# Kernel tuning notes

Measured on AMD Instinct MI355X. Metric: run time of the kernel, lower is better.

The kernel has to match this reference:

```python
"""Hybrid parallel-branch decoder layer (Griffin-style gated merge of three mixers).

Inputs:
  x         (BATCH, SEQ, D_MODEL) float32 residual stream
  mem       (BATCH, MEM_LEN, D_MODEL) float32 fixed memory tokens
  positions (BATCH, SEQ) int32 absolute positions (rotary phase)
  per-layer parameters stacked along a leading DEPTH axis
Output:
  (BATCH, SEQ, D_MODEL) float32 residual stream after DEPTH layers.

Each layer: h = RMSNorm(x); one combined input projection of h feeds
  A) chunked causal gMLP spatial gating (chunks of 128, masked 128x128 per group)
  B) DeepSeek-style multi-head latent attention (low-rank q / kv, decoupled rotary key)
  C) 4-head cross-attention into the memory tokens
Each branch output is multiplied by a SiLU gate path of its own width, projected to
D_MODEL, merged with per-channel sigmoid gates computed from h, passed through one
output projection, RMSNorm-ed again (sandwich norm) and added to the residual.
"""
import jax, jax.numpy as jnp
from jax import lax
import numpy as np

D_MODEL = 2048
BATCH = 1
SEQ = 8192
DEPTH = 1

EPS = 1e-6
MEM_LEN = 256

CHUNK = 128
A_GROUP_DIM = 128
A_GROUPS = D_MODEL // A_GROUP_DIM
A_WIDTH = A_GROUPS * A_GROUP_DIM

QK_NOPE = 128
QK_ROPE = 64
V_DIM = 128
MLA_HEADS = D_MODEL // V_DIM
Q_LORA = 512
KV_LORA = 512
MLA_WIDTH = MLA_HEADS * V_DIM
QK_DIM = QK_NOPE + QK_ROPE
ROPE_THETA = 10000.0
Q_BLOCK = 128

MEM_HEADS = 4
MEM_HEAD_DIM = D_MODEL // MEM_HEADS
MEM_WIDTH = MEM_HEADS * MEM_HEAD_DIM

N_BRANCH = 3
BRANCH_WIDTH = D_MODEL

IN_SIZES = (A_WIDTH, A_WIDTH, A_WIDTH,
            Q_LORA, KV_LORA, QK_ROPE, MLA_WIDTH,
            MEM_WIDTH, MEM_WIDTH)
IN_TOTAL = int(sum(IN_SIZES))
IN_SPLITS = [int(o) for o in np.cumsum(IN_SIZES)[:-1]]


def rmsnorm(x, g):
    xf = x.astype(jnp.float32)
    xf = xf * lax.rsqrt(jnp.mean(xf * xf, axis=-1, keepdims=True) + EPS)
    return xf.astype(x.dtype) * g


def layernorm(x, g, b):
    xf = x.astype(jnp.float32)
    mu = jnp.mean(xf, axis=-1, keepdims=True)
    var = jnp.mean(jnp.square(xf - mu), axis=-1, keepdims=True)
    return ((xf - mu) * lax.rsqrt(var + EPS)).astype(x.dtype) * g + b


def rope_tables(positions):
    inv_freq = 1.0 / (ROPE_THETA ** (jnp.arange(0, QK_ROPE, 2, dtype=jnp.float32) / QK_ROPE))
    ang = positions.astype(jnp.float32)[..., None] * inv_freq
    return jnp.cos(ang), jnp.sin(ang)


def apply_rope(t, cos, sin):
    t1, t2 = jnp.split(t, 2, axis=-1)
    cos = cos.astype(t.dtype)
    sin = sin.astype(t.dtype)
    return jnp.concatenate([t1 * cos - t2 * sin, t2 * cos + t1 * sin], axis=-1)


def chunked_spatial_gating(u_raw, v_raw, ln_g, ln_b, w_s, b_s):
    B, S, _ = u_raw.shape
    u = jax.nn.gelu(u_raw)
    v = layernorm(jax.nn.gelu(v_raw), ln_g, ln_b)
    vc = v.reshape(B, S // CHUNK, CHUNK, A_GROUPS, A_GROUP_DIM)
    causal = jnp.tril(jnp.ones((CHUNK, CHUNK), dtype=w_s.dtype))
    ws = w_s * causal[None]
    sv = jnp.einsum('gts,bcsgd->bctgd', ws, vc) + b_s.T[None, None, :, :, None]
    return u * sv.reshape(B, S, A_WIDTH)


def latent_attention(c_q, c_kv, k_rope, cos, sin, q_norm_g, w_uq, kv_norm_g, w_ukv):
    B, S, _ = c_q.shape
    q = (rmsnorm(c_q, q_norm_g) @ w_uq).reshape(B, S, MLA_HEADS, QK_DIM)
    q_nope, q_pe = jnp.split(q, [QK_NOPE], axis=-1)
    q_pe = apply_rope(q_pe, cos[:, :, None, :], sin[:, :, None, :])
    q = jnp.concatenate([q_nope, q_pe], axis=-1)

    kv = (rmsnorm(c_kv, kv_norm_g) @ w_ukv).reshape(B, S, MLA_HEADS, QK_NOPE + V_DIM)
    k_nope, v = jnp.split(kv, [QK_NOPE], axis=-1)
    k_pe = apply_rope(k_rope, cos, sin)
    k_pe = jnp.broadcast_to(k_pe[:, :, None, :], (B, S, MLA_HEADS, QK_ROPE))
    k = jnp.concatenate([k_nope, k_pe], axis=-1)

    qh = q.transpose(0, 2, 1, 3)
    kh = k.transpose(0, 2, 1, 3)
    vh = v.transpose(0, 2, 1, 3)
    n_blk = S // Q_BLOCK
    q_blocks = qh.reshape(B, MLA_HEADS, n_blk, Q_BLOCK, QK_DIM).transpose(2, 0, 1, 3, 4)
    scale = QK_DIM ** -0.5
    key_pos = jnp.arange(S)

    def one_block(args):
        qi, bi = args
        s = jnp.einsum('bhqd,bhkd->bhqk', qi, kh).astype(jnp.float32) * scale
        q_pos = bi * Q_BLOCK + jnp.arange(Q_BLOCK)
        mask = key_pos[None, :] <= q_pos[:, None]
        s = jnp.where(mask[None, None], s, -1e30)
        p = jax.nn.softmax(s, axis=-1).astype(vh.dtype)
        return jnp.einsum('bhqk,bhkd->bhqd', p, vh)

    o = lax.map(one_block, (q_blocks, jnp.arange(n_blk)))
    return o.transpose(1, 0, 3, 2, 4).reshape(B, S, MLA_WIDTH)


def memory_attention(q_m, mem, mem_norm_g, w_mem_kv):
    B, S, _ = q_m.shape
    kv = rmsnorm(mem, mem_norm_g) @ w_mem_kv
    k_m, v_m = jnp.split(kv.reshape(B, MEM_LEN, 2, MEM_HEADS, MEM_HEAD_DIM), 2, axis=2)
    k_m, v_m = k_m[:, :, 0], v_m[:, :, 0]
    q = q_m.reshape(B, S, MEM_HEADS, MEM_HEAD_DIM)
    s = jnp.einsum('bshd,bmhd->bhsm', q, k_m).astype(jnp.float32) * (MEM_HEAD_DIM ** -0.5)
    p = jax.nn.softmax(s, axis=-1).astype(v_m.dtype)
    return jnp.einsum('bhsm,bmhd->bshd', p, v_m).reshape(B, S, MEM_WIDTH)


def hybrid_layer(x, mem, cos, sin, g_pre, w_in, a_ln_g, a_ln_b, a_w_s, a_b_s,
                 q_norm_g, w_uq, kv_norm_g, w_ukv, mem_norm_g, w_mem_kv,
                 w_gate, b_gate, w_branch, w_out, g_post):
    B, S, D = x.shape
    h = rmsnorm(x, g_pre)
    proj = h @ w_in
    u, v, z_a, c_q, c_kv, k_rope, z_b, q_m, z_m = jnp.split(proj, IN_SPLITS, axis=-1)

    y_a = chunked_spatial_gating(u, v, a_ln_g, a_ln_b, a_w_s, a_b_s) * jax.nn.silu(z_a)
    y_b = latent_attention(c_q, c_kv, k_rope, cos, sin, q_norm_g, w_uq, kv_norm_g, w_ukv) * jax.nn.silu(z_b)
    y_m = memory_attention(q_m, mem, mem_norm_g, w_mem_kv) * jax.nn.silu(z_m)

    y = jnp.stack([y_a, y_b, y_m], axis=2)
    p = jnp.einsum('bsnc,ncd->bsnd', y, w_branch)
    gates = jax.nn.sigmoid(h @ w_gate + b_gate).reshape(B, S, N_BRANCH, D)
    merged = jnp.sum(gates * p, axis=2)
    out = merged @ w_out
    return x + rmsnorm(out, g_post)


def setup_inputs(seed: int = 0) -> dict:
    key = jax.random.key(seed)
    ks = jax.random.split(key, 24)
    f32 = jnp.float32
    L, D = DEPTH, D_MODEL

    def w(k, shape, fan_in):
        return jax.random.normal(k, shape, f32) * (fan_in ** -0.5)

    def gain(k, shape):
        return 1.0 + 0.02 * jax.random.normal(k, shape, f32)

    def bias(k, shape):
        return 0.01 * jax.random.normal(k, shape, f32)

    return {
        "x": jax.random.normal(ks[0], (BATCH, SEQ, D), f32),
        "mem": jax.random.normal(ks[1], (BATCH, MEM_LEN, D), f32),
        "positions": jnp.broadcast_to(jnp.arange(SEQ, dtype=jnp.int32)[None], (BATCH, SEQ)),
        "g_pre": gain(ks[2], (L, D)),
        "w_in": w(ks[3], (L, D, IN_TOTAL), D),
        "a_ln_g": gain(ks[4], (L, A_WIDTH)),
        "a_ln_b": bias(ks[5], (L, A_WIDTH)),
        "a_w_s": w(ks[6], (L, A_GROUPS, CHUNK, CHUNK), CHUNK),
        "a_b_s": gain(ks[7], (L, A_GROUPS, CHUNK)),
        "q_norm_g": gain(ks[8], (L, Q_LORA)),
        "w_uq": w(ks[9], (L, Q_LORA, MLA_HEADS * QK_DIM), Q_LORA),
        "kv_norm_g": gain(ks[10], (L, KV_LORA)),
        "w_ukv": w(ks[11], (L, KV_LORA, MLA_HEADS * (QK_NOPE + V_DIM)), KV_LORA),
        "mem_norm_g": gain(ks[12], (L, D)),
        "w_mem_kv": w(ks[13], (L, D, 2 * MEM_WIDTH), D),
        "w_gate": w(ks[14], (L, D, N_BRANCH * D), D),
        "b_gate": bias(ks[15], (L, N_BRANCH * D)),
        "w_branch": w(ks[16], (L, N_BRANCH, BRANCH_WIDTH, D), BRANCH_WIDTH),
        "w_out": w(ks[17], (L, D, D), D),
        "g_post": gain(ks[18], (L, D)),
    }


def reference(x, mem, positions, g_pre, w_in, a_ln_g, a_ln_b, a_w_s, a_b_s,
              q_norm_g, w_uq, kv_norm_g, w_ukv, mem_norm_g, w_mem_kv,
              w_gate, b_gate, w_branch, w_out, g_post):
    cos, sin = rope_tables(positions)
    for l in range(DEPTH):
        x = hybrid_layer(x, mem, cos, sin, g_pre[l], w_in[l], a_ln_g[l], a_ln_b[l],
                         a_w_s[l], a_b_s[l], q_norm_g[l], w_uq[l], kv_norm_g[l], w_ukv[l],
                         mem_norm_g[l], w_mem_kv[l], w_gate[l], b_gate[l], w_branch[l],
                         w_out[l], g_post[l])
    return x
```

## Files before the change

kernel.hip:

```cpp
#include <hip/hip_runtime.h>
#include <hip/hip_cooperative_groups.h>
#include <cstdio>
#include <cstdint>
namespace cg = cooperative_groups;

#ifndef MK_SINGLE
#define MK_SINGLE 1
#endif

#define LAS __attribute__((address_space(3)))
typedef unsigned short bf16_t;
typedef short bf16x8 __attribute__((ext_vector_type(8)));
typedef short s16x4 __attribute__((ext_vector_type(4)));
typedef float f32x4 __attribute__((ext_vector_type(4)));
typedef float f32x2 __attribute__((ext_vector_type(2)));
typedef float f32x16 __attribute__((ext_vector_type(16)));
typedef unsigned u32x4 __attribute__((ext_vector_type(4)));
typedef unsigned u32x2 __attribute__((ext_vector_type(2)));

constexpr int S = 8192, D = 2048, ML = 256, NH = 16, DQK = 192, DV = 128;
constexpr int IN_TOTAL = 13376, NT_IN = 77;
constexpr float EPS = 1e-6f, LOG2E = 1.4426950408889634f;
constexpr float QSCALE = 0.07216878364870322f * 1.4426950408889634f;
constexpr float MSCALE = 0.04419417382415922f * 1.4426950408889634f;
constexpr int NTHREADS = 512, NWAVES = 8;
constexpr int RING_BYTES = 131072, XCH_OFF = RING_BYTES, BARST_OFF = XCH_OFF + 8192, LDS_BYTES = 147456;
constexpr size_t CTL_ZERO_BYTES = 16384;

constexpr size_t MiB = 1u << 20;
constexpr size_t WS_CS = 1 * MiB;
constexpr size_t WS_VST = 3 * MiB;
constexpr size_t WS_CQST = 5 * MiB;
constexpr size_t WS_CKVST = 5 * MiB + 256 * 1024;
constexpr size_t WS_VMR = 5 * MiB + 512 * 1024;
constexpr size_t WS_OST = 6 * MiB;
constexpr size_t WS_WSM = 7 * MiB;
constexpr size_t WS_KR = 8 * MiB;
constexpr size_t WS_KMH = 9 * MiB;
constexpr size_t WS_VMT = 10 * MiB;
constexpr size_t WS_WUQ = 11 * MiB;
constexpr size_t WS_WUKV = 14 * MiB;
constexpr size_t WS_WIN = 18 * MiB;
constexpr size_t WS_WMEM = 95 * MiB;
constexpr size_t WS_H = 111 * MiB;
constexpr size_t WS_MEMN = 143 * MiB;
constexpr size_t WS_UG = 144 * MiB;
constexpr size_t WS_VG = 176 * MiB;
constexpr size_t WS_ZA = 208 * MiB;
constexpr size_t WS_CQ = 240 * MiB;
constexpr size_t WS_CKV = 248 * MiB;
constexpr size_t WS_QMH = 256 * MiB;
constexpr size_t WS_G = 288 * MiB;
constexpr size_t WS_VB = 384 * MiB;
constexpr size_t WS_QB = 18 * MiB;
constexpr size_t WS_KB = 66 * MiB;
constexpr size_t WS_P = 114 * MiB;
constexpr size_t WS_WBR = 240 * MiB;
constexpr size_t WS_WOUT = 264 * MiB;
constexpr size_t WS_MP = 18 * MiB;
constexpr size_t WS_MERGED = 82 * MiB;
constexpr size_t WS_END = 416 * MiB;

typedef __bf16 bf16x2_t __attribute__((ext_vector_type(2)));
__device__ __forceinline__ unsigned cvt_pk_bf16(float lo, float hi) { const f32x2 v = {lo, hi}; const bf16x2_t b = __builtin_convertvector(v, bf16x2_t); return __builtin_bit_cast(unsigned, b); }
__device__ __forceinline__ float bf_lo(unsigned w) { return __uint_as_float(w << 16); }
__device__ __forceinline__ float bf_hi(unsigned w) { return __uint_as_float(w & 0xffff0000u); }
__device__ __forceinline__ u32x4 pack8(const float* v) { u32x4 w; w.x = cvt_pk_bf16(v[0], v[1]); w.y = cvt_pk_bf16(v[2], v[3]); w.z = cvt_pk_bf16(v[4], v[5]); w.w = cvt_pk_bf16(v[6], v[7]); return w; }
__device__ __forceinline__ void unpack8(u32x4 w, float* v) { v[0] = bf_lo(w.x); v[1] = bf_hi(w.x); v[2] = bf_lo(w.y); v[3] = bf_hi(w.y); v[4] = bf_lo(w.z); v[5] = bf_hi(w.z); v[6] = bf_lo(w.w); v[7] = bf_hi(w.w); }
__device__ __forceinline__ float fast_rcp(float x) { return __builtin_amdgcn_rcpf(x); }
__device__ __forceinline__ float fast_exp2(float x) { return __builtin_amdgcn_exp2f(x); }
__device__ __forceinline__ float act_gelu(float x) { const float u = x * (1.f + 0.044715f * x * x); return x * fast_rcp(1.f + fast_exp2(-2.3022081983f * u)); }
__device__ __forceinline__ float act_silu(float x) { return x * fast_rcp(1.f + fast_exp2(-LOG2E * x)); }
__device__ __forceinline__ float act_sigmoid(float x) { return fast_rcp(1.f + fast_exp2(-LOG2E * x)); }
__device__ __forceinline__ float wave_sum(float v) {
#pragma unroll
    for (int o = 1; o < 64; o <<= 1) v += __shfl_xor(v, o);
    return v;
}

// ... 128 lines not shown
                        const f32x4 a = acc[ai][0][m][0], b = acc[ai][0][m][1]; const float t1[4] = {a[0], a[2], b[0], b[2]}, t2[4] = {a[1], a[3], b[1], b[3]};
                        float o1[4], o2[4];
#pragma unroll
                        for (int j = 0; j < 4; ++j) { const f32x2 cs = CS[row * 32 + i0 + j]; o1[j] = t1[j] * cs.x - t2[j] * cs.y; o2[j] = t2[j] * cs.x + t1[j] * cs.y; }
                        u32x2 w1, w2; w1.x = cvt_pk_bf16(o1[0], o1[1]); w1.y = cvt_pk_bf16(o1[2], o1[3]); w2.x = cvt_pk_bf16(o2[0], o2[1]); w2.y = cvt_pk_bf16(o2[2], o2[3]);
                        *(u32x2*)(KR + (size_t)row * 64 + i0) = w1; *(u32x2*)(KR + (size_t)row * 64 + 32 + i0) = w2; }
            }
            return;
        }
        bf16_t* dst; int ldc, cbase = 0; int act = 0;
        float scale = 1.f; int stat = 0; float* stp = nullptr; const float* bias = nullptr;
        if (mode == M_GELU)           { dst = (bf16_t*)(ws + WS_UG); ldc = D; cbase = pn * 256; act = 1; }
        else if (mode == M_GELU_STAT) { dst = (bf16_t*)(ws + WS_VG); ldc = D; cbase = (pn - 8) * 256; act = 1; stat = 2; stp = (float*)(ws + WS_VST) + (size_t)((pn - 8) * 4 + wc) * S * 2; }
        else if (mode == M_SILU)      { act = 2; ldc = D; if (pn < 24) { dst = (bf16_t*)(ws + WS_ZA); cbase = (pn - 16) * 256; } else if (pn < 37) { dst = (bf16_t*)dout; cbase = (pn - 29) * 256; } else { dst = (bf16_t*)dout + (size_t)S * D; cbase = (pn - 45) * 256; } }
        else if (mode == M_RAW_SS)    { ldc = 512; stat = 1; if (pn < 26) { dst = (bf16_t*)(ws + WS_CQ); cbase = (pn - 24) * 256; stp = (float*)(ws + WS_CQST) + (size_t)((pn - 24) * 4 + wc) * S; }
                                        else { dst = (bf16_t*)(ws + WS_CKV); cbase = (pn - 26) * 256; stp = (float*)(ws + WS_CKVST) + (size_t)((pn - 26) * 4 + wc) * S; } }
        else if (mode == M_QM)        { const int t = pn - 37; dst = (bf16_t*)(ws + WS_QMH) + (size_t)(t >> 1) * S * 512; ldc = 512; cbase = (t & 1) * 256; scale = MSCALE; }
        else if (mode == M_GATE)      { dst = (bf16_t*)(ws + WS_G); ldc = 3 * D; cbase = (pn - 53) * 256; act = 3; bias = bgate + cbase; }
        else if (mode == M_MEMK)      { dst = (bf16_t*)(ws + WS_KMH) + (size_t)(pn >> 1) * ML * 512; ldc = 512; cbase = (pn & 1) * 256; }
        else                          { dst = (bf16_t*)(ws + WS_VMT); ldc = ML; cbase = 0; }
#pragma unroll
        for (int ai = 0; ai < 2; ++ai)
#pragma unroll
            for (int m = 0; m < 4; ++m) { const int rt = ai * 128 + wr * 64 + m * 16 + fr; float s1 = 0.f, s2 = 0.f;
#pragma unroll
                for (int bj = 0; bj < 2; ++bj) { const int ct = bj * 128 + wc * 32 + 8 * fq;
                    float v[8] = {acc[ai][bj][m][0][0], acc[ai][bj][m][0][1], acc[ai][bj][m][0][2], acc[ai][bj][m][0][3], acc[ai][bj][m][1][0], acc[ai][bj][m][1][1], acc[ai][bj][m][1][2], acc[ai][bj][m][1][3]};
                    if (act == 1) {
#pragma unroll
                        for (int j = 0; j < 8; ++j) v[j] = act_gelu(v[j]);
                    } else if (act == 2) {
#pragma unroll
                        for (int j = 0; j < 8; ++j) v[j] = act_silu(v[j]);
                    } else if (act == 3) { const f32x4 b0 = *(const f32x4*)(bias + ct), b1 = *(const f32x4*)(bias + ct + 4);
#pragma unroll
                        for (int j = 0; j < 4; ++j) { v[j] = act_sigmoid(v[j] + b0[j]); v[4 + j] = act_sigmoid(v[4 + j] + b1[j]); }
                    } else {
#pragma unroll
                        for (int j = 0; j < 8; ++j) v[j] *= scale;
                    }
                    if (stat) {
#pragma unroll
                        for (int j = 0; j < 8; ++j) { s1 += v[j]; s2 += v[j] * v[j]; }
                    }
                    *(u32x4*)(dst + (size_t)(row0 + rt) * ldc + cbase + ct) = pack8(v);
                }
                if (stat) { s1 += __shfl_xor(s1, 16); s1 += __shfl_xor(s1, 32); s2 += __shfl_xor(s2, 16); s2 += __shfl_xor(s2, 32);
                    if (fq == 0) { if (stat == 2) *(f32x2*)(stp + (size_t)(row0 + rt) * 2) = (f32x2){s1, s2}; else stp[row0 + rt] = s2; } }
            }
    }
};

struct SchedP1 {
    const unsigned char* ws; int G, c;
    __device__ __forceinline__ bool next(int i, Unit& u) const {
        const int L = i * G + c; constexpr int NMAIN = 32 * NT_IN;
        if (L >= NMAIN + 16) return false;
        if (L < NMAIN) { const int wg = (L % 8) * (NMAIN / 8) + L / 8; constexpr int nig = 8 * NT_IN; const int gid = wg / nig, w = wg % nig; const int pm = gid * 8 + (w % 8), pn = w / 8;
            u.pm = pm; u.pn = pn; u.A = (const char*)(ws + WS_H) + (size_t)pm * 256 * D * 2; u.B = (const char*)(ws + WS_WIN) + (size_t)pn * 256 * D * 2;
            u.mode = pn < 8 ? M_GELU : pn < 16 ? M_GELU_STAT : pn < 24 ? M_SILU : pn < 28 ? M_RAW_SS : pn == 28 ? M_KROPE : pn < 37 ? M_SILU : pn < 45 ? M_QM : pn < 53 ? M_SILU : M_GATE; }
        else if (L < NMAIN + 8) { const int pn = L - NMAIN; u.pm = 0; u.pn = pn; u.A = (const char*)(ws + WS_MEMN); u.B = (const char*)(ws + WS_WMEM) + (size_t)pn * 256 * D * 2; u.mode = M_MEMK; }
        else { const int pm = L - NMAIN - 8; u.pm = pm; u.pn = 0; u.A = (const char*)(ws + WS_WMEM) + (size_t)(2048 + pm * 256) * D * 2; u.B = (const char*)(ws + WS_MEMN); u.mode = M_MEMV; }
        return true;
    }
};

struct EpiP2 {
    __device__ __forceinline__ bool keep_acc(const Unit&) const { return false; }
    unsigned char* ws; LAS float* xch;
    __device__ __forceinline__ void operator()(f32x4 (&acc)[2][2][4][2], const Unit& u, int wr, int wc, int fr, int fq) const {
        const int mode = u.mode, row0 = u.pm * 256;
        if (mode == M_MEMS) {
            LAS float* XM = xch; LAS float* XS = xch + 1024;
#pragma unroll
            for (int ai = 0; ai < 2; ++ai)
#pragma unroll
                for (int m = 0; m < 4; ++m) { float t = -1e30f;
#pragma unroll
                    for (int bj = 0; bj < 2; ++bj)
#pragma unroll
                        for (int n = 0; n < 2; ++n) { const f32x4 x = acc[ai][bj][m][n]; t = fmaxf(t, fmaxf(fmaxf(x[0], x[1]), fmaxf(x[2], x[3]))); }
                    t = fmaxf(t, __shfl_xor(t, 16)); t = fmaxf(t, __shfl_xor(t, 32));
                    if (fq == 0) XM[(ai * 128 + wr * 64 + m * 16 + fr) * 4 + wc] = t; }
            asm volatile("s_waitcnt lgkmcnt(0)" ::: "memory"); __builtin_amdgcn_s_barrier(); asm volatile("" ::: "memory");
#pragma unroll
            for (int ai = 0; ai < 2; ++ai)
#pragma unroll
                for (int m = 0; m < 4; ++m) { const int rt = ai * 128 + wr * 64 + m * 16 + fr; const f32x4 q = *(const LAS f32x4*)(XM + rt * 4);
                    const float mxr = fmaxf(fmaxf(q[0], q[1]), fmaxf(q[2], q[3])); float s = 0.f;
#pragma unroll
                    for (int bj = 0; bj < 2; ++bj)
#pragma unroll
                        for (int n = 0; n < 2; ++n)
#pragma unroll
                            for (int e = 0; e < 4; ++e) { const float x = fast_exp2(acc[ai][bj][m][n][e] - mxr); acc[ai][bj][m][n][e] = x; s += x; }
                    s += __shfl_xor(s, 16); s += __shfl_xor(s, 32);
                    if (fq == 0) XS[rt * 4 + wc] = s; }
            asm volatile("s_waitcnt lgkmcnt(0)" ::: "memory"); __builtin_amdgcn_s_barrier(); asm volatile("" ::: "memory");
            bf16_t* P = (bf16_t*)(ws + WS_P) + (size_t)u.pn * S * 256;
#pragma unroll
            for (int ai = 0; ai < 2; ++ai)
#pragma unroll
                for (int m = 0; m < 4; ++m) { const int rt = ai * 128 + wr * 64 + m * 16 + fr; const f32x4 q = *(const LAS f32x4*)(XS + rt * 4);
                    const float iv = fast_rcp((q[0] + q[1]) + (q[2] + q[3]));
#pragma unroll
                    for (int bj = 0; bj < 2; ++bj) { float v[8];
#pragma unroll
                        for (int j = 0; j < 8; ++j) v[j] = acc[ai][bj][m][j >> 2][j & 3] * iv;
                        *(u32x4*)(P + (size_t)(row0 + rt) * 256 + bj * 128 + wc * 32 + 8 * fq) = pack8(v); } }
            return;
// ... 142 lines not shown
struct WTile { const float* W; bf16_t* WT; const float* kgain; int K, N, row_off, map, k0, n0; float sc; };
struct WSeg { const float* W; bf16_t* WT; const float* kgain; int K, N, row_off, map; float sc; };
__device__ __forceinline__ WTile wtile_of(const WSeg& s, int r) { WTile t; t.W = s.W; t.WT = s.WT; t.kgain = s.kgain; t.K = s.K; t.N = s.N; t.row_off = s.row_off; t.map = s.map; t.sc = s.sc;
    const int nblk = s.N / 64; t.k0 = 64 * (r / nblk); t.n0 = 64 * (r % nblk); return t; }
__device__ __forceinline__ void wtile_issue(const WTile& t, f32x4 (&r)[16], int lane) {
    const float* p = t.W + (size_t)(t.k0 + (lane >> 4)) * t.N + t.n0 + 4 * (lane & 15);
#pragma unroll
    for (int q = 0; q < 16; ++q) r[q] = *(const f32x4*)(p + (size_t)(4 * q) * t.N);
}
__device__ __forceinline__ void wtile_finish(const WTile& t, const f32x4 (&r)[16], LAS float* scr, int lane) {
#pragma unroll
    for (int q = 0; q < 16; ++q) { const int k = 4 * q + (lane >> 4); f32x4 v = r[q] * t.sc; if (t.kgain) v = v * t.kgain[t.k0 + k];
        *(LAS f32x4*)(scr + k * 64 + ((4 * (lane & 15)) ^ (((k >> 3) & 7) << 3))) = v; }
    asm volatile("s_waitcnt lgkmcnt(0)" ::: "memory");
    const int c = lane & 7;
#pragma unroll
    for (int j = 0; j < 8; ++j) { const int n = (lane >> 3) + 8 * j; const LAS float* s = scr + (8 * c) * 64 + (n ^ (c << 3));
        u32x4 o; o.x = cvt_pk_bf16(s[0 * 64], s[1 * 64]); o.y = cvt_pk_bf16(s[2 * 64], s[3 * 64]); o.z = cvt_pk_bf16(s[4 * 64], s[5 * 64]); o.w = cvt_pk_bf16(s[6 * 64], s[7 * 64]);
        *(u32x4*)(t.WT + (size_t)(t.row_off + map_row(t.map, t.n0 + n)) * t.K + t.k0 + 8 * c) = o; }
    asm volatile("s_waitcnt lgkmcnt(0)" ::: "memory");
}
template <int NSEG> __device__ __forceinline__ WTile wtile_decode(const WSeg (&seg)[NSEG], int it) {
    int r = it;
#pragma unroll
    for (int s = 0; s < NSEG - 1; ++s) { const int cnt = (seg[s].K / 64) * (seg[s].N / 64); if (r < cnt) return wtile_of(seg[s], r); r -= cnt; }
    return wtile_of(seg[NSEG - 1], r);
}
template <int NSEG> __device__ __forceinline__ void wconv_run(const WSeg (&seg)[NSEG], int ntiles, int it0, int stride, LAS float* scr, int lane) {
    if (it0 >= ntiles) return;
    f32x4 ra[16], rb[16];
    WTile ta = wtile_decode(seg, it0), tb = ta; wtile_issue(ta, ra, lane);
    for (int it = it0; it < ntiles; it += 2 * stride) {
        const bool hb = it + stride < ntiles; if (hb) { tb = wtile_decode(seg, it + stride); wtile_issue(tb, rb, lane); }
        wtile_finish(ta, ra, scr, lane);
        if (!hb) break;
        const bool ha = it + 2 * stride < ntiles; if (ha) { ta = wtile_decode(seg, it + 2 * stride); wtile_issue(ta, ra, lane); }
        wtile_finish(tb, rb, scr, lane);
    }
}
__device__ __forceinline__ void rms_row_to_bf16(const float* xrow, const float* g, bf16_t* orow, int lane) {
    const f32x4* xr = (const f32x4*)xrow + lane; const f32x4* gr = (const f32x4*)g + lane;
    f32x4 v[8]; float s = 0.f;
#pragma unroll
    for (int j = 0; j < 8; ++j) { v[j] = xr[64 * j]; s += (v[j].x * v[j].x + v[j].y * v[j].y) + (v[j].z * v[j].z + v[j].w * v[j].w); }
    const float rs = 1.0f / sqrtf(wave_sum(s) * (1.f / D) + EPS);
    u32x2* o8 = (u32x2*)orow + lane;
#pragma unroll
    for (int j = 0; j < 8; ++j) { const f32x4 gg = gr[64 * j]; u32x2 w; w.x = cvt_pk_bf16(v[j].x * rs * gg.x, v[j].y * rs * gg.y); w.y = cvt_pk_bf16(v[j].z * rs * gg.z, v[j].w * rs * gg.w); o8[64 * j] = w; }
}
__device__ __forceinline__ void phase0(const Ptrs& P, LAS unsigned char* lds, int vcu, int G, int tid, int lane, int wave) {
    unsigned char* ws = P.ws;
    LAS float* scr = (LAS float*)(lds + wave * 16384);
    const int gw = vcu * NWAVES + wave, NGW = G * NWAVES;
    { const WSeg seg[5] = {
          {P.in[4], (bf16_t*)(ws + WS_WIN), nullptr, D, IN_TOTAL, 0, MAP_WIN, 1.f},
          {P.in[15], (bf16_t*)(ws + WS_WIN), nullptr, D, 6144, 53 * 256, MAP_ID, 1.f},
          {P.in[10], (bf16_t*)(ws + WS_WUQ), P.in[9], 512, 3072, 0, MAP_UQ, QSCALE},
          {P.in[12], (bf16_t*)(ws + WS_WUKV), P.in[11], 512, 4096, 0, MAP_ID, 1.f},
          {P.in[14], (bf16_t*)(ws + WS_WMEM), nullptr, D, 4096, 0, MAP_ID, 1.f}};
      constexpr int NT0 = 32 * (IN_TOTAL / 64) + 32 * 96 + 8 * 48 + 8 * 64 + 32 * 64;
      wconv_run(seg, NT0, gw, NGW, scr, lane); }
    { u32x4* z = (u32x4*)((bf16_t*)(ws + WS_WIN) + (size_t)7232 * D); const int n16 = 192 * D * 2 / 16;
      for (int i = vcu * NTHREADS + tid; i < n16; i += G * NTHREADS) z[i] = (u32x4){0u, 0u, 0u, 0u}; }
    const int gwr = gw >= 416 ? gw - 416 : gw + NGW - 416;
    for (int m = gwr; m < S + ML; m += NGW) {
        if (m < S) rms_row_to_bf16(P.in[0] + (size_t)m * D, P.in[3], (bf16_t*)(ws + WS_H) + (size_t)m * D, lane);
        else rms_row_to_bf16(P.in[1] + (size_t)(m - S) * D, P.in[13], (bf16_t*)(ws + WS_MEMN) + (size_t)(m - S) * D, lane);
    }
    { const int* pos = (const int*)P.in[2]; f32x2* CS = (f32x2*)(ws + WS_CS);
      for (int e = vcu * NTHREADS + tid; e < S * 32; e += G * NTHREADS) { const int row = e >> 5, i = e & 31;
          const double inv = exp2(-(double)i * (13.287712379549449 / 32.0));
          const float invf = (float)inv; const float angf = (float)pos[row] * invf;
          const double a = (double)angf; const double k = rint(a * 0.15915494309189535); const float r = (float)(a - k * 6.283185307179586);
          CS[e] = (f32x2){__cosf(r), __sinf(r)}; } }
    { const float* w = P.in[7]; bf16_t* o = (bf16_t*)(ws + WS_WSM);
      for (int e = vcu * NTHREADS + tid; e < 16 * 128 * 128 / 2; e += G * NTHREADS) { const int idx = e * 2, t = (idx >> 7) & 127, s = idx & 127;
          const float a = s <= t ? w[idx] : 0.f, b = (s + 1) <= t ? w[idx + 1] : 0.f; ((unsigned*)o)[e] = cvt_pk_bf16(a, b); } }
}
__device__ __forceinline__ void phase_wconv2(const Ptrs& P, LAS unsigned char* lds, int wg0, int nwg, int lane, int wave) {
    unsigned char* ws = P.ws; LAS float* scr = (LAS float*)(lds + wave * 16384);
    const int gw = wg0 * NWAVES + wave, NGW = nwg * NWAVES;
    const WSeg seg[4] = {
        {P.in[17], (bf16_t*)(ws + WS_WBR), nullptr, D, D, 0, MAP_ID, 1.f},
        {P.in[17] + (size_t)D * D, (bf16_t*)(ws + WS_WBR), nullptr, D, D, D, MAP_ID, 1.f},
        {P.in[17] + (size_t)2 * D * D, (bf16_t*)(ws + WS_WBR), nullptr, D, D, 2 * D, MAP_ID, 1.f},
        {P.in[18], (bf16_t*)(ws + WS_WOUT), nullptr, D, D, 0, MAP_ID, 1.f}};
    wconv_run(seg, 4 * 32 * 32, gw, NGW, scr, lane);
}

namespace att {
constexpr int NW = 8, QBLK = 32, KVBLK = 64, QB = 256;
constexpr int SHM_V = KVBLK * DV * 2, SHM_K = KVBLK * DQK * 2;
constexpr float THR = 6.f;
#define SBAR() __builtin_amdgcn_sched_barrier(0)
#define KSWZ(row, colB) ((row) * 384 + ((colB) ^ ((((row) >> 1) & 7) << 4)))
__device__ __forceinline__ int v_st(int k, int c) { const int kk = (k & ~0xC) | ((k & 4) << 1) | ((k & 8) >> 1); return ((kk >> 3) * 4 + (c >> 5)) * 512 + ((kk & 7) * 32 + (c & 31)) * 2; }
__device__ __forceinline__ int v_rd_base(int lane) { return ((lane & 3) << 3) | (((lane >> 2) & 3) << 6) | (((lane >> 4) & 1) << 5) | (((lane >> 5) & 1) << 8); }
constexpr int v_rd_off(int d0, int ks, int half) { return d0 * 512 + ks * 4096 + half * 2048; }
__device__ __forceinline__ int crow(int r, int hi) { return (r & 3) + 8 * (r >> 2) + 4 * hi; }
__device__ __forceinline__ void mask_tile(f32x16& p0, f32x16& p1, int dq) {
    const float NEG = -__builtin_inff();
#pragma unroll
    for (int r = 0; r < 16; ++r) { const int c = (r & 3) + 8 * (r >> 2); if (dq - c < 0) p0[r] = NEG; if (dq - c - 32 < 0) p1[r] = NEG; }
}
__device__ __forceinline__ void partialSM(f32x16& p0, f32x16& p1, float& m_reg, float& mn, float& alpha) {
    float pmax = p0[0];
#pragma unroll
    for (int r = 1; r < 16; ++r) pmax = fmaxf(pmax, p0[r]);
#pragma unroll
    for (int r = 0; r < 16; ++r) pmax = fmaxf(pmax, p1[r]);
    { auto rr = __builtin_amdgcn_permlane32_swap(__float_as_uint(pmax), __float_as_uint(pmax), false, false); pmax = fmaxf(__uint_as_float(rr[0]), __uint_as_float(rr[1])); }
    if (__builtin_expect(__all((pmax - m_reg) <= THR), 1)) { mn = m_reg; alpha = 1.f; }
    else { mn = fmaxf(m_reg, pmax); alpha = fast_exp2(m_reg - mn); m_reg = mn; }
#pragma unroll
    for (int r = 0; r < 16; ++r) p0[r] = p0[r] - mn;
#pragma unroll
    for (int r = 0; r < 16; ++r) p1[r] = p1[r] - mn;
#pragma unroll
    for (int r = 0; r < 16; ++r) p0[r] = fast_exp2(p0[r]);
}
__device__ __forceinline__ void finishSM(f32x16& p0, f32x16& p1, float alpha, float& l_reg, bf16x8& pa0, bf16x8& pa1, bf16x8& pa2, bf16x8& pa3) {
#pragma unroll
    for (int r = 0; r < 16; ++r) p1[r] = fast_exp2(p1[r]);
    float ps = 0;
#pragma unroll
    for (int r = 0; r < 16; ++r) ps += p0[r];
#pragma unroll
    for (int r = 0; r < 16; ++r) ps += p1[r];
    { auto rr = __builtin_amdgcn_permlane32_swap(__float_as_uint(ps), __float_as_uint(ps), false, false); ps = __uint_as_float(rr[0]) + __uint_as_float(rr[1]); }
    l_reg = l_reg * alpha + ps;
#define PK4(P, B_, OUT) do { unsigned a0 = cvt_pk_bf16(P[B_+0], P[B_+1]), a1 = cvt_pk_bf16(P[B_+2], P[B_+3]); unsigned b0 = cvt_pk_bf16(P[B_+4], P[B_+5]), b1 = cvt_pk_bf16(P[B_+6], P[B_+7]); \
        auto r0 = __builtin_amdgcn_permlane32_swap(a0, b0, false, false); auto r1 = __builtin_amdgcn_permlane32_swap(a1, b1, false, false); \
        u32x4 w = {r0[0], r1[0], r0[1], r1[1]}; OUT = *reinterpret_cast<bf16x8*>(&w); } while (0)
    PK4(p0, 0, pa0); PK4(p0, 8, pa1); PK4(p1, 0, pa2); PK4(p1, 8, pa3);
#undef PK4
}
#define TRRD(dst, off) asm volatile("ds_read_b64_tr_b16 %0, %1 offset:%2" : "=&v"(dst) : "v"(vb0), "i"(off) : "memory")
#define PV_D0(OO, VBOFF, d0) do { s16x4 l0, l1, l2, l3, h0, h1, h2, h3; constexpr int b_ = (VBOFF) + v_rd_off(d0, 0, 0); \
        TRRD(l0, b_); TRRD(h0, b_ + 2048); TRRD(l1, b_ + 4096); TRRD(h1, b_ + 6144); TRRD(l2, b_ + 8192); TRRD(h2, b_ + 10240); TRRD(l3, b_ + 12288); TRRD(h3, b_ + 14336); \
        asm volatile("s_waitcnt lgkmcnt(0)" ::: "memory"); SBAR(); \
// ... 192 lines not shown
        if ((++sp & 255u) == 0u) { if (xb_ld(&bar[XB_TMO])) break; if (sp > XB_SPIN_CAP) { atomicAdd(&bar[XB_TMO], 1u); break; } }
    }
    nloc = mine > 0u ? mine : 1u; nx = cnt > 0u ? cnt : 1u;
}
__device__ __forceinline__ void xcd_barrier(unsigned* bar, volatile LAS unsigned* st, const int tid) {
    asm volatile("s_waitcnt vmcnt(0)" ::: "memory");
    __syncthreads();
    if (tid == 0) {
        const unsigned x = xb_xcc_id();
        __builtin_amdgcn_s_waitcnt(0);
        unsigned nloc = st[0], nx = st[1];
        if (nloc == 0u) { xcd_barrier_complete(bar, x, nloc, nx); st[0] = nloc; st[1] = nx; }
        const unsigned old = xb_add(&bar[XB_XSUB(x)], 1u);
        const unsigned gen = old / nloc;
        if (old + 1u == (gen + 1u) * nloc) {
            __builtin_amdgcn_fence(__ATOMIC_RELEASE, "agent");
            asm volatile("s_waitcnt vmcnt(0)" ::: "memory");
            const unsigned og = xb_add(&bar[XB_TOP], 1u);
            const unsigned tg = og / nx;
            if (og + 1u == (tg + 1u) * nx) xb_add(&bar[XB_TOPGEN], 1u);
            else XB_SPIN(xb_ld(&bar[XB_TOPGEN]) == tg, bar);
            __builtin_amdgcn_fence(__ATOMIC_ACQUIRE, "agent");
            xb_add(&bar[XB_XGEN(x)], 1u);
            asm volatile("s_waitcnt vmcnt(0)" ::: "memory");
        } else {
            XB_SPIN(xb_ld(&bar[XB_XGEN(x)]) == gen, bar);
            __builtin_amdgcn_fence(__ATOMIC_ACQUIRE, "agent");
            asm volatile("s_waitcnt vmcnt(0)" ::: "memory");
        }
    }
    __syncthreads();
}

typedef const __attribute__((address_space(4))) Ptrs* KargPtr;
#define PHASE_ENV() KargPtr kp_ = (KargPtr)__builtin_amdgcn_kernarg_segment_ptr(); asm volatile("" : "+s"(kp_)); \
    const int wave = wave0_; int lane = (int)__builtin_amdgcn_mbcnt_hi(~0u, __builtin_amdgcn_mbcnt_lo(~0u, 0u)); asm volatile("" : "+v"(lane)); const int tid = wave * 64 + lane; \
    int G = gridDim.x, c = blockIdx.x; asm volatile("" : "+s"(G), "+s"(c)); const int vcu = (G % 8 == 0) ? (c % 8) * (G / 8) + c / 8 : c; \
    unsigned char* ws = kp_->ws; unsigned char* dout = (unsigned char*)kp_->out; (void)lane; (void)wave; (void)vcu; (void)ws; (void)dout
__global__ void __launch_bounds__(NTHREADS, 2) hybrid_fwd(Ptrs Punused) {
    extern __shared__ __attribute__((aligned(16))) unsigned char lds_raw[];
    LAS unsigned char* lds = (LAS unsigned char*)lds_raw;
    const int wave0_ = __builtin_amdgcn_readfirstlane((int)threadIdx.x >> 6);
    int lo, hi; { KargPtr k0 = (KargPtr)__builtin_amdgcn_kernarg_segment_ptr(); lo = k0->ph_lo; hi = k0->ph_hi; }
#define IN(k) (lo <= (k) && (k) < hi)
#if MK_SINGLE
    volatile LAS unsigned* bst_ = (volatile LAS unsigned*)(lds + BARST_OFF);
    { if ((int)threadIdx.x == 0) { bst_[0] = 0u; bst_[1] = 0u; KargPtr k0 = (KargPtr)__builtin_amdgcn_kernarg_segment_ptr(); (void)xb_add(&((unsigned*)k0->ws)[XB_XCNT(xb_xcc_id())], 1u); } __syncthreads(); }
#define SEAM(k) do { if (IN(k) && IN((k) + 1)) { PHASE_ENV(); if ((k) == 0 && kp_->use_cg) cg::this_grid().sync(); else xcd_barrier((unsigned*)ws, bst_, tid); } } while (0)
#else
#define SEAM(k) do { } while (0)
#endif
    if (IN(0)) { PHASE_ENV(); Ptrs P; { const __attribute__((address_space(4))) unsigned long long* s_ = (const __attribute__((address_space(4))) unsigned long long*)kp_; unsigned long long* d_ = (unsigned long long*)&P; _Pragma("unroll") for (int i_ = 0; i_ < (int)(sizeof(Ptrs) / 8); ++i_) d_[i_] = s_[i_]; } phase0(P, lds, vcu, G, tid, lane, wave); }
    SEAM(0);
    if (IN(1)) { PHASE_ENV(); SchedP1 Sc{ws, G, c}; EpiP1 E{ws, dout, kp_->in[16]}; pg8::gemm_phase<2048>(lds, Sc, E, tid); }
    SEAM(1);
    if (IN(2)) { PHASE_ENV();
        { const f32x2* st = (const f32x2*)(ws + WS_VST); f32x2* mr = (f32x2*)(ws + WS_VMR);
          for (int row = c * 32 + (tid >> 4); row < S; row += G * 32) { const int sub = tid & 15;
              const f32x2 p0 = st[(size_t)sub * S + row], p1 = st[(size_t)(sub + 16) * S + row]; float s1 = p0.x + p1.x, s2 = p0.y + p1.y;
#pragma unroll
              for (int o = 1; o < 16; o <<= 1) { s1 += __shfl_xor(s1, o); s2 += __shfl_xor(s2, o); }
              const float mean = s1 * (1.f / D); const float var = fmaxf(s2 * (1.f / D) - mean * mean, 0.f); if (sub == 0) mr[row] = (f32x2){mean, 1.0f / sqrtf(var + EPS)}; } }
        SchedP2 Sc{ws, G, c}; EpiP2 E{ws, (LAS float*)(lds + XCH_OFF)}; pg8::gemm_phase<512>(lds, Sc, E, tid);
    }
    SEAM(2);
    if (IN(3)) {
        { PHASE_ENV();
          if (c < 224) { const int v2 = (c & 7) * 28 + (c >> 3), h = v2 / 14, b = v2 - h * 14;
            const bf16_t* Qh = (const bf16_t*)(ws + WS_QB) + (size_t)h * S * DQK; const bf16_t* Kh = (const bf16_t*)(ws + WS_KB) + (size_t)h * S * DQK; const bf16_t* Vh = (const bf16_t*)(ws + WS_VB) + (size_t)h * S * DV;
            bf16_t* ZY = (bf16_t*)dout + h * DV;
            const int qa = b == 0 ? 30 : b < 3 ? 29 - b : b < 10 ? 28 - b : b == 10 ? 31 : b == 11 ? 29 : b == 12 ? 26 : 18;
            const int qc = b < 10 ? 36 - qa : b == 10 ? 2 : b == 11 ? 3 : b == 12 ? 5 : 10;
            const int qd = b == 10 ? 0 : b == 11 ? 1 : b == 12 ? 4 : 7;
            att::attn_block3(Qh, Kh, Vh, ZY, qa * 256, (char*)lds_raw, tid); att::attn_block3(Qh, Kh, Vh, ZY, qc * 256, (char*)lds_raw, tid);
            if (b >= 10) att::attn_block3(Qh, Kh, Vh, ZY, qd * 256, (char*)lds_raw, tid); } }
        { PHASE_ENV(); if (c >= 224) { SchedP3b Sc{ws, 32, c - 224}; EpiMulZ E{dout}; pg8::gemm_phase<256>(lds, Sc, E, tid); } }
        { PHASE_ENV(); if (c >= 224) { const int mw = c - 224; const float* lng = kp_->in[5]; const float* lnb = kp_->in[6]; const float* bs = kp_->in[8];
            att::MixRegs ra, rb; att::MixInv inv;
            att::mixer_issue(ws, mw >> 4, mw & 15, tid, ra); att::mixer_inv(ws, lng, lnb, bs, mw & 15, tid, inv);
            for (int it = mw; it < 1024; it += 64) {
                const int it1 = it + 32, it2 = it + 64;
                if (it1 < 1024) att::mixer_issue(ws, it1 >> 4, mw & 15, tid, rb);
                att::mixer_block(ws, it >> 4, mw & 15, (char*)lds_raw, tid, ra, inv);
                if (it1 >= 1024) break;
                if (it2 < 1024) att::mixer_issue(ws, it2 >> 4, mw & 15, tid, ra);
                att::mixer_block(ws, it1 >> 4, mw & 15, (char*)lds_raw, tid, rb, inv);
            } } }
        { PHASE_ENV(); Ptrs P; { const __attribute__((address_space(4))) unsigned long long* s_ = (const __attribute__((address_space(4))) unsigned long long*)kp_; unsigned long long* d_ = (unsigned long long*)&P; _Pragma("unroll") for (int i_ = 0; i_ < (int)(sizeof(Ptrs) / 8); ++i_) d_[i_] = s_[i_]; } if (c < 224) phase_wconv2(P, lds, c, 224, lane, wave); }
    }
    SEAM(3);
    if (IN(4)) { PHASE_ENV(); SchedP4 Sc{ws, dout, G, c}; EpiP4 E{ws}; pg8::gemm_phase<2048>(lds, Sc, E, tid); }
    SEAM(4);
    if (IN(5)) { PHASE_ENV(); SchedP5 Sc{ws, G, c}; EpiP5 E{ws, (float*)dout}; pg8::gemm_phase<2048>(lds, Sc, E, tid); }
    SEAM(5);
    if (IN(6)) { PHASE_ENV();
        const float* st = (const float*)(ws + WS_OST); const float* x = kp_->in[0]; const float* gp = kp_->in[19]; float* outp = (float*)dout;
        for (int row = vcu * NWAVES + wave; row < S; row += G * NWAVES) {
            float s = lane < 32 ? st[(size_t)lane * S + row] : 0.f; s = wave_sum(s);
            const float rs = 1.0f / sqrtf(s * (1.f / D) + EPS);
            const f32x4* xr = (const f32x4*)(x + (size_t)row * D); f32x4* orow = (f32x4*)(outp + (size_t)row * D); const f32x4* gr = (const f32x4*)gp; const u32x4* ob = (const u32x4*)((const bf16_t*)(ws + WS_MP) + (size_t)row * D);
#pragma unroll
            for (int j = 0; j < 4; ++j) { const int q = 64 * j + lane; float a[8]; unpack8(ob[q], a); const f32x4 x0 = xr[2 * q], x1 = xr[2 * q + 1], g0 = gr[2 * q], g1 = gr[2 * q + 1];
                orow[2 * q] = x0 + (f32x4){a[0], a[1], a[2], a[3]} * rs * g0; orow[2 * q + 1] = x1 + (f32x4){a[4], a[5], a[6], a[7]} * rs * g1; }
        }
    }
#undef IN
#undef SEAM
}

extern "C" void kernel_launch(void* const* d_in, const int* in_sizes, int n_in, void* d_out, int out_size, void* d_ws, size_t ws_size, hipStream_t stream) {
    static int grid = 0;
    if (grid == 0) {
        if (n_in != 20 || out_size != S * D || ws_size < WS_END) { fprintf(stderr, "kernel_launch: unexpected shapes (n_in %d out %d ws %zu)\n", n_in, out_size, ws_size); grid = -1; return; }
        int dev = 0, cus = 0, per_cu = 0;
        (void)hipGetDevice(&dev); (void)hipDeviceGetAttribute(&cus, hipDeviceAttributeMultiprocessorCount, dev);
        (void)hipFuncSetAttribute((const void*)hybrid_fwd, hipFuncAttributeMaxDynamicSharedMemorySize, LDS_BYTES);
        (void)hipOccupancyMaxActiveBlocksPerMultiprocessor(&per_cu, (const void*)hybrid_fwd, NTHREADS, LDS_BYTES);
        if (per_cu < 1) { fprintf(stderr, "kernel_launch: occupancy query reports %d blocks per CU\n", per_cu); }
        grid = cus;
        (void)hipGetLastError();
    }
    if (grid < 0) return;
    Ptrs p{};
    for (int i = 0; i < 20; ++i) p.in[i] = (const float*)d_in[i];
    p.out = (float*)d_out; p.ws = (unsigned char*)d_ws;
#if MK_SINGLE
    (void)hipMemsetAsync(d_ws, 0, CTL_ZERO_BYTES, stream);
    p.ph_lo = 0; p.ph_hi = 7;
    void* args[] = {&p};
    hipError_t e = hipLaunchCooperativeKernel((const void*)hybrid_fwd, dim3(grid), dim3(NTHREADS), args, LDS_BYTES, stream);
    if (e != hipSuccess) fprintf(stderr, "cooperative launch failed: %s (grid %d)\n", hipGetErrorString(e), grid);
#else
    for (int k = 0; k < 7; ++k) { p.ph_lo = k; p.ph_hi = k + 1; hipLaunchKernelGGL(hybrid_fwd, dim3(grid), dim3(NTHREADS), LDS_BYTES, stream, p); }
#endif
}
```

Before: 1.358 ms.

## Defer mem/uq/ukv weight conversion into phase-1 tail workgroups with flag sync

```diff
diff --git a/kernel.hip b/kernel.hip
--- a/kernel.hip
+++ b/kernel.hip
@@ -25,6 +25,7 @@
 constexpr float MSCALE = 0.04419417382415922f * 1.4426950408889634f;
 constexpr int NTHREADS = 512, NWAVES = 8;
 constexpr int RING_BYTES = 131072, XCH_OFF = RING_BYTES, BARST_OFF = XCH_OFF + 8192, LDS_BYTES = 147456;
+#define XB_WMEM 3520
 constexpr size_t CTL_ZERO_BYTES = 16384;
 
 constexpr size_t MiB = 1u << 20;
@@ -259,10 +260,13 @@
 };
 
 struct SchedP1 {
-    const unsigned char* ws; int G, c;
+    const unsigned char* ws; int G, c; int nconv;
     __device__ __forceinline__ bool next(int i, Unit& u) const {
         const int L = i * G + c; constexpr int NMAIN = 32 * NT_IN;
         if (L >= NMAIN + 16) return false;
+        if (L >= NMAIN) { unsigned* fl = (unsigned*)ws + XB_WMEM; unsigned sp = 0u;
+            while (__hip_atomic_load(fl, __ATOMIC_RELAXED, __HIP_MEMORY_SCOPE_AGENT) < (unsigned)nconv) { __builtin_amdgcn_s_sleep(2); if (++sp > (1u << 22)) break; }
+            __builtin_amdgcn_fence(__ATOMIC_ACQUIRE, "agent"); }
         if (L < NMAIN) { const int wg = (L % 8) * (NMAIN / 8) + L / 8; constexpr int nig = 8 * NT_IN; const int gid = wg / nig, w = wg % nig; const int pm = gid * 8 + (w % 8), pn = w / 8;
             u.pm = pm; u.pn = pn; u.A = (const char*)(ws + WS_H) + (size_t)pm * 256 * D * 2; u.B = (const char*)(ws + WS_WIN) + (size_t)pn * 256 * D * 2;
             u.mode = pn < 8 ? M_GELU : pn < 16 ? M_GELU_STAT : pn < 24 ? M_SILU : pn < 28 ? M_RAW_SS : pn == 28 ? M_KROPE : pn < 37 ? M_SILU : pn < 45 ? M_QM : pn < 53 ? M_SILU : M_GATE; }
@@ -511,17 +515,15 @@
     unsigned char* ws = P.ws;
     LAS float* scr = (LAS float*)(lds + wave * 16384);
     const int gw = vcu * NWAVES + wave, NGW = G * NWAVES;
-    { const WSeg seg[5] = {
+    { const WSeg seg[2] = {
           {P.in[4], (bf16_t*)(ws + WS_WIN), nullptr, D, IN_TOTAL, 0, MAP_WIN, 1.f},
-          {P.in[15], (bf16_t*)(ws + WS_WIN), nullptr, D, 6144, 53 * 256, MAP_ID, 1.f},
-          {P.in[10], (bf16_t*)(ws + WS_WUQ), P.in[9], 512, 3072, 0, MAP_UQ, QSCALE},
-          {P.in[12], (bf16_t*)(ws + WS_WUKV), P.in[11], 512, 4096, 0, MAP_ID, 1.f},
-          {P.in[14], (bf16_t*)(ws + WS_WMEM), nullptr, D, 4096, 0, MAP_ID, 1.f}};
-      constexpr int NT0 = 32 * (IN_TOTAL / 64) + 32 * 96 + 8 * 48 + 8 * 64 + 32 * 64;
+          {P.in[15], (bf16_t*)(ws + WS_WIN), nullptr, D, 6144, 53 * 256, MAP_ID, 1.f}};
+      constexpr int NT0 = 32 * (IN_TOTAL / 64) + 32 * 96;
       wconv_run(seg, NT0, gw, NGW, scr, lane); }
     { u32x4* z = (u32x4*)((bf16_t*)(ws + WS_WIN) + (size_t)7232 * D); const int n16 = 192 * D * 2 / 16;
       for (int i = vcu * NTHREADS + tid; i < n16; i += G * NTHREADS) z[i] = (u32x4){0u, 0u, 0u, 0u}; }
-    const int gwr = gw >= 416 ? gw - 416 : gw + NGW - 416;
+    constexpr int NT0R = (32 * (IN_TOTAL / 64) + 32 * 96) % (256 * NWAVES);
+    const int gwr = gw >= NT0R ? gw - NT0R : gw + NGW - NT0R;
     for (int m = gwr; m < S + ML; m += NGW) {
         if (m < S) rms_row_to_bf16(P.in[0] + (size_t)m * D, P.in[3], (bf16_t*)(ws + WS_H) + (size_t)m * D, lane);
         else rms_row_to_bf16(P.in[1] + (size_t)(m - S) * D, P.in[13], (bf16_t*)(ws + WS_MEMN) + (size_t)(m - S) * D, lane);
@@ -536,15 +538,23 @@
       for (int e = vcu * NTHREADS + tid; e < 16 * 128 * 128 / 2; e += G * NTHREADS) { const int idx = e * 2, t = (idx >> 7) & 127, s = idx & 127;
           const float a = s <= t ? w[idx] : 0.f, b = (s + 1) <= t ? w[idx + 1] : 0.f; ((unsigned*)o)[e] = cvt_pk_bf16(a, b); } }
 }
-__device__ __forceinline__ void phase_wconv2(const Ptrs& P, LAS unsigned char* lds, int wg0, int nwg, int lane, int wave) {
+__device__ __forceinline__ void phase_wconv2(const Ptrs& P, LAS unsigned char* lds, int part, int wg0, int nwg, int lane, int wave) {
     unsigned char* ws = P.ws; LAS float* scr = (LAS float*)(lds + wave * 16384);
     const int gw = wg0 * NWAVES + wave, NGW = nwg * NWAVES;
-    const WSeg seg[4] = {
-        {P.in[17], (bf16_t*)(ws + WS_WBR), nullptr, D, D, 0, MAP_ID, 1.f},
-        {P.in[17] + (size_t)D * D, (bf16_t*)(ws + WS_WBR), nullptr, D, D, D, MAP_ID, 1.f},
-        {P.in[17] + (size_t)2 * D * D, (bf16_t*)(ws + WS_WBR), nullptr, D, D, 2 * D, MAP_ID, 1.f},
-        {P.in[18], (bf16_t*)(ws + WS_WOUT), nullptr, D, D, 0, MAP_ID, 1.f}};
-    wconv_run(seg, 4 * 32 * 32, gw, NGW, scr, lane);
+    if (part == 0) {
+        const WSeg seg[3] = {
+            {P.in[14], (bf16_t*)(ws + WS_WMEM), nullptr, D, 4096, 0, MAP_ID, 1.f},
+            {P.in[10], (bf16_t*)(ws + WS_WUQ), P.in[9], 512, 3072, 0, MAP_UQ, QSCALE},
+            {P.in[12], (bf16_t*)(ws + WS_WUKV), P.in[11], 512, 4096, 0, MAP_ID, 1.f}};
+        wconv_run(seg, 32 * 64 + 8 * 48 + 8 * 64, gw, NGW, scr, lane);
+    } else {
+        const WSeg seg[4] = {
+            {P.in[17], (bf16_t*)(ws + WS_WBR), nullptr, D, D, 0, MAP_ID, 1.f},
+            {P.in[17] + (size_t)D * D, (bf16_t*)(ws + WS_WBR), nullptr, D, D, D, MAP_ID, 1.f},
+            {P.in[17] + (size_t)2 * D * D, (bf16_t*)(ws + WS_WBR), nullptr, D, D, 2 * D, MAP_ID, 1.f},
+            {P.in[18], (bf16_t*)(ws + WS_WOUT), nullptr, D, D, 0, MAP_ID, 1.f}};
+        wconv_run(seg, 4 * 32 * 32, gw, NGW, scr, lane);
+    }
 }
 
 namespace att {
@@ -843,7 +853,13 @@
 #endif
     if (IN(0)) { PHASE_ENV(); Ptrs P; { const __attribute__((address_space(4))) unsigned long long* s_ = (const __attribute__((address_space(4))) unsigned long long*)kp_; unsigned long long* d_ = (unsigned long long*)&P; _Pragma("unroll") for (int i_ = 0; i_ < (int)(sizeof(Ptrs) / 8); ++i_) d_[i_] = s_[i_]; } phase0(P, lds, vcu, G, tid, lane, wave); }
     SEAM(0);
-    if (IN(1)) { PHASE_ENV(); SchedP1 Sc{ws, G, c}; EpiP1 E{ws, dout, kp_->in[16]}; pg8::gemm_phase<2048>(lds, Sc, E, tid); }
+    if (IN(1)) {
+        { PHASE_ENV(); const int nfull = (32 * NT_IN + 16) % G;
+          if (nfull == 0 || c >= nfull) { Ptrs P; { const __attribute__((address_space(4))) unsigned long long* s_ = (const __attribute__((address_space(4))) unsigned long long*)kp_; unsigned long long* d_ = (unsigned long long*)&P; _Pragma("unroll") for (int i_ = 0; i_ < (int)(sizeof(Ptrs) / 8); ++i_) d_[i_] = s_[i_]; }
+              phase_wconv2(P, lds, 0, c - nfull, G - nfull, lane, wave);
+              asm volatile("s_waitcnt vmcnt(0)" ::: "memory"); __syncthreads();
+              if (tid == 0) { __builtin_amdgcn_fence(__ATOMIC_RELEASE, "agent"); asm volatile("s_waitcnt vmcnt(0)" ::: "memory"); (void)__hip_atomic_fetch_add((unsigned*)ws + XB_WMEM, 1u, __ATOMIC_RELAXED, __HIP_MEMORY_SCOPE_AGENT); } } }
+        { PHASE_ENV(); const int nfull = (32 * NT_IN + 16) % G; SchedP1 Sc{ws, G, c, nfull == 0 ? G : G - nfull}; EpiP1 E{ws, dout, kp_->in[16]}; pg8::gemm_phase<2048>(lds, Sc, E, tid); } }
     SEAM(1);
     if (IN(2)) { PHASE_ENV();
         { const f32x2* st = (const f32x2*)(ws + WS_VST); f32x2* mr = (f32x2*)(ws + WS_VMR);
@@ -877,7 +893,7 @@
                 if (it2 < 1024) att::mixer_issue(ws, it2 >> 4, mw & 15, tid, ra);
                 att::mixer_block(ws, it1 >> 4, mw & 15, (char*)lds_raw, tid, rb, inv);
             } } }
-        { PHASE_ENV(); Ptrs P; { const __attribute__((address_space(4))) unsigned long long* s_ = (const __attribute__((address_space(4))) unsigned long long*)kp_; unsigned long long* d_ = (unsigned long long*)&P; _Pragma("unroll") for (int i_ = 0; i_ < (int)(sizeof(Ptrs) / 8); ++i_) d_[i_] = s_[i_]; } if (c < 224) phase_wconv2(P, lds, c, 224, lane, wave); }
+        { PHASE_ENV(); Ptrs P; { const __attribute__((address_space(4))) unsigned long long* s_ = (const __attribute__((address_space(4))) unsigned long long*)kp_; unsigned long long* d_ = (unsigned long long*)&P; _Pragma("unroll") for (int i_ = 0; i_ < (int)(sizeof(Ptrs) / 8); ++i_) d_[i_] = s_[i_]; } if (c < 224) phase_wconv2(P, lds, 1, c, 224, lane, wave); }
     }
     SEAM(3);
     if (IN(4)) { PHASE_ENV(); SchedP4 Sc{ws, dout, G, c}; EpiP4 E{ws}; pg8::gemm_phase<2048>(lds, Sc, E, tid); }
```

Result: no change. 1.340 ms (-1.3%).
